# Performance work log

Measured on AMD Instinct MI355X. Metric: run time of the kernel, lower is better.

The kernel has to match this reference:

```python
"""Hybrid autoregressive decoder trunk: interleaved layers alternating multi-head latent attention
(DeepSeek-V3 style, decoupled rotary key) and sliding-window grouped-query attention with learned
attention sinks and ALiBi (gpt-oss style, window 128). Every layer is followed by a squared-ReLU MLP.
Every sub-layer is pre-RMSNorm + adaLN shift/scale/gate from a per-sequence conditioning vector c.
Inputs: x (BATCH, SEQ, D_MODEL) f32, c (BATCH, D_MODEL) f32, positions (BATCH, SEQ) int32.
Output: (BATCH, SEQ, D_MODEL).
"""
import jax, jax.numpy as jnp
from jax import lax
import numpy as np


D_MODEL = 1024
BATCH = 2
SEQ = 8192
DEPTH = 2

N_MIXERS = 2
N_LAYERS_A = (DEPTH + 1) // 2
N_LAYERS_B = DEPTH // 2
MLA_HEADS = 8
QK_NOPE = 128
QK_ROPE = 64
V_DIM = 128
Q_LORA = 384
KV_LORA = 256
ROPE_THETA = 10000.0
SWA_HEADS = 16
SWA_KV_HEADS = 4
SWA_HEAD_DIM = 64
WINDOW = 128
D_FF = 4 * D_MODEL
BLOCK_Q = 128
EPS = 1e-6


def rmsnorm(x, g):
    xf = x.astype(jnp.float32)
    y = xf * lax.rsqrt(jnp.mean(xf * xf, axis=-1, keepdims=True) + EPS)
    return (y * g.astype(jnp.float32)).astype(x.dtype)


def modulate(x, g, shift, scale):
    return rmsnorm(x, g) * (1.0 + scale[:, None, :]) + shift[:, None, :]


def rope(x, positions):
    half = QK_ROPE // 2
    inv_freq = ROPE_THETA ** (-jnp.arange(half, dtype=jnp.float32) / half)
    ang = positions.astype(jnp.float32)[..., None] * inv_freq
    shape = ang.shape[:2] + (1,) * (x.ndim - 3) + (half,)
    cos = jnp.cos(ang).reshape(shape)
    sin = jnp.sin(ang).reshape(shape)
    xf = x.astype(jnp.float32)
    x1, x2 = xf[..., :half], xf[..., half:]
    out = jnp.concatenate([x1 * cos - x2 * sin, x1 * sin + x2 * cos], axis=-1)
    return out.astype(x.dtype)


def alibi_slopes(n_heads):
    return jnp.asarray(2.0 ** (-8.0 * np.arange(1, n_heads + 1) / n_heads), dtype=jnp.float32)


def mla(h, positions, w_dq, g_q, w_uq, w_dkv, g_kv, w_ukv, w_o):
    B, S, _ = h.shape
    H = MLA_HEADS
    cq = rmsnorm(h @ w_dq, g_q)
    q = (cq @ w_uq).reshape(B, S, H, QK_NOPE + QK_ROPE)
    q_nope = q[..., :QK_NOPE]
    q_rope = rope(q[..., QK_NOPE:], positions)
    ckv_kr = h @ w_dkv
    ckv = rmsnorm(ckv_kr[..., :KV_LORA], g_kv)
    k_rope = rope(ckv_kr[..., KV_LORA:], positions)
    kv = (ckv @ w_ukv).reshape(B, S, H, QK_NOPE + V_DIM)
    k_nope, v = kv[..., :QK_NOPE], kv[..., QK_NOPE:]
    scale = (QK_NOPE + QK_ROPE) ** -0.5
    n_blk = S // BLOCK_Q
    qn_blk = q_nope.reshape(B, n_blk, BLOCK_Q, H, QK_NOPE).transpose(1, 0, 2, 3, 4)
    qr_blk = q_rope.reshape(B, n_blk, BLOCK_Q, H, QK_ROPE).transpose(1, 0, 2, 3, 4)
    key_idx = jnp.arange(S)

    def one_block(args):
        i, qn, qr = args
        s = (jnp.einsum('bqhd,bkhd->bhqk', qn, k_nope)
             + jnp.einsum('bqhr,bkr->bhqk', qr, k_rope)).astype(jnp.float32) * scale
        q_idx = i * BLOCK_Q + jnp.arange(BLOCK_Q)
        causal = key_idx[None, :] <= q_idx[:, None]
        s = jnp.where(causal[None, None], s, -jnp.inf)
        p = jax.nn.softmax(s, axis=-1).astype(v.dtype)
        return jnp.einsum('bhqk,bkhd->bqhd', p, v)

    o = lax.map(one_block, (jnp.arange(n_blk), qn_blk, qr_blk))
    o = o.transpose(1, 0, 2, 3, 4).reshape(B, S, H * V_DIM)
    return o @ w_o


def swa(h, w_qkv, b_qkv, sinks, w_o, b_o):
    B, S, _ = h.shape
    Hq, Hk, Dh, W = SWA_HEADS, SWA_KV_HEADS, SWA_HEAD_DIM, WINDOW
    G = Hq // Hk
    qkv = h @ w_qkv + b_qkv
    q = qkv[..., :Hq * Dh]
    k = qkv[..., Hq * Dh:(Hq + Hk) * Dh].reshape(B, S, Hk, Dh)
    v = qkv[..., (Hq + Hk) * Dh:].reshape(B, S, Hk, Dh)
    n_blk = S // W
    qb = q.reshape(B, n_blk, W, Hk, G, Dh)

    def band(t):
        tb = t.reshape(B, n_blk, W, Hk, Dh)
        prev = jnp.pad(tb[:, :-1], ((0, 0), (1, 0), (0, 0), (0, 0), (0, 0)))
        return jnp.concatenate([prev, tb], axis=2)

    kb, vb = band(k), band(v)
    s = jnp.einsum('bnqkgd,bnjkd->bnkgqj', qb, kb).astype(jnp.float32) * (Dh ** -0.5)
    dist = W + jnp.arange(W)[:, None] - jnp.arange(2 * W)[None, :]
    in_window = (dist >= 0) & (dist < W)
    real_key = (jnp.arange(n_blk)[:, None] > 0) | (jnp.arange(2 * W)[None, :] >= W)
    mask = in_window[None] & real_key[:, None, :]
    slopes = alibi_slopes(Hq).reshape(Hk, G)
    s = s - slopes[:, :, None, None] * dist.astype(jnp.float32)
    s = jnp.where(mask[None, :, None, None], s, -jnp.inf)
    sink = sinks.astype(jnp.float32).reshape(Hk, G)[:, :, None]
    m = jnp.maximum(s.max(axis=-1), sink)
    p = jnp.exp(s - m[..., None])
    denom = p.sum(axis=-1) + jnp.exp(sink - m)
    p = (p / denom[..., None]).astype(vb.dtype)
    o = jnp.einsum('bnkgqj,bnjkd->bnqkgd', p, vb).reshape(B, S, Hq * Dh)
    return o @ w_o + b_o


def setup_inputs(seed: int = 0) -> dict:
    key = jax.random.key(seed)
    ks = jax.random.split(key, 24)
    f32 = jnp.float32

    def w(k, shape, fan_in, gain=1.0):
        return jax.random.normal(k, shape, f32) * (gain * fan_in ** -0.5)

    def g(k, shape):
        return 1.0 + 0.05 * jax.random.normal(k, shape, f32)

    A, Bn = N_LAYERS_A, N_LAYERS_B
    x = jax.random.normal(ks[0], (BATCH, SEQ, D_MODEL), f32)
    c = jax.random.normal(ks[1], (BATCH, D_MODEL), f32)
    positions = (jnp.arange(SEQ, dtype=jnp.int32)[None, :]
                 + jax.random.randint(ks[2], (BATCH, 1), 0, 1024, dtype=jnp.int32))
    return {
        'x': x,
        'c': c,
        'positions': positions,
        'w_ada': w(ks[3], (DEPTH, D_MODEL, 6 * D_MODEL), D_MODEL, 0.5),
        'b_ada': 0.02 * jax.random.normal(ks[4], (DEPTH, 6 * D_MODEL), f32),
        'g_mix': g(ks[5], (DEPTH, D_MODEL)),
        'g_mlp': g(ks[6], (DEPTH, D_MODEL)),
        'mla_w_dq': w(ks[7], (A, D_MODEL, Q_LORA), D_MODEL),
        'mla_g_q': g(ks[8], (A, Q_LORA)),
        'mla_w_uq': w(ks[9], (A, Q_LORA, MLA_HEADS * (QK_NOPE + QK_ROPE)), Q_LORA),
        'mla_w_dkv': w(ks[10], (A, D_MODEL, KV_LORA + QK_ROPE), D_MODEL),
        'mla_g_kv': g(ks[11], (A, KV_LORA)),
        'mla_w_ukv': w(ks[12], (A, KV_LORA, MLA_HEADS * (QK_NOPE + V_DIM)), KV_LORA),
        'mla_w_o': w(ks[13], (A, MLA_HEADS * V_DIM, D_MODEL), MLA_HEADS * V_DIM),
        'swa_w_qkv': w(ks[14], (Bn, D_MODEL, (SWA_HEADS + 2 * SWA_KV_HEADS) * SWA_HEAD_DIM), D_MODEL),
        'swa_b_qkv': 0.02 * jax.random.normal(ks[15], (Bn, (SWA_HEADS + 2 * SWA_KV_HEADS) * SWA_HEAD_DIM), f32),
        'swa_sinks': 0.5 * jax.random.normal(ks[16], (Bn, SWA_HEADS), f32),
        'swa_w_o': w(ks[17], (Bn, SWA_HEADS * SWA_HEAD_DIM, D_MODEL), SWA_HEADS * SWA_HEAD_DIM),
        'swa_b_o': 0.02 * jax.random.normal(ks[18], (Bn, D_MODEL), f32),
        'w_ff1': w(ks[19], (DEPTH, D_MODEL, D_FF), D_MODEL),
        'w_ff2': w(ks[20], (DEPTH, D_FF, D_MODEL), D_FF),
        'g_final': g(ks[21], (D_MODEL,)),
    }


def reference(x, c, positions, w_ada, b_ada, g_mix, g_mlp,
              mla_w_dq, mla_g_q, mla_w_uq, mla_w_dkv, mla_g_kv, mla_w_ukv, mla_w_o,
              swa_w_qkv, swa_b_qkv, swa_sinks, swa_w_o, swa_b_o,
              w_ff1, w_ff2, g_final):
    cond = jax.nn.silu(c)
    for i in range(DEPTH):
        mod = cond @ w_ada[i] + b_ada[i]
        sh1, sc1, gt1, sh2, sc2, gt2 = jnp.split(mod, 6, axis=-1)
        h = modulate(x, g_mix[i], sh1, sc1)
        j = i // N_MIXERS
        if i % N_MIXERS == 0:
            y = mla(h, positions, mla_w_dq[j], mla_g_q[j], mla_w_uq[j], mla_w_dkv[j],
                    mla_g_kv[j], mla_w_ukv[j], mla_w_o[j])
        else:
            y = swa(h, swa_w_qkv[j], swa_b_qkv[j], swa_sinks[j], swa_w_o[j], swa_b_o[j])
        x = x + gt1[:, None, :] * y
        h = modulate(x, g_mlp[i], sh2, sc2)
        y = jnp.square(jax.nn.relu(h @ w_ff1[i])) @ w_ff2[i]
        x = x + gt2[:, None, :] * y
    return rmsnorm(x, g_final)
```

## Files before the change

### kernel.hip

```cpp
#include <hip/hip_runtime.h>
#include <cstdio>
#include <cstdint>

typedef unsigned short bf16_t;
constexpr int BATCH = 2, SEQ = 8192, DM = 1024, M = BATCH * SEQ, FF = 4096;
constexpr int QL = 384, KVL = 256, NHM = 8, QKD = 192, VDM = 128;
constexpr int ND = 768;
constexpr int SHQ = 16, SHK = 4, SHD = 64, SWIN = 128;
constexpr float EPS = 1e-6f;
constexpr float LOG2E = 1.4426950408889634f;
constexpr float C2_MLA = 0.07216878364870322f * LOG2E;
constexpr float C2_SWA = 0.125f * LOG2E;

constexpr size_t MiB = 1u << 20;
constexpr size_t WS_CTL = 0, CTL_ZERO_BYTES = 1 * MiB;
constexpr size_t WS_MOD = 1 * MiB;
constexpr size_t WS_BIASD = WS_MOD + 2 * 2 * 6144 * 4;
constexpr size_t WS_BIASU = WS_BIASD + 2 * ND * 4;
constexpr size_t WS_BIASQ = WS_BIASU + 2 * 2 * FF * 4;
constexpr size_t WS_RSTDX = WS_BIASQ + 2 * 1536 * 4;
static_assert(WS_RSTDX + (size_t)M * 4 <= 2 * MiB, "small arrays");
constexpr size_t WS_SSQ1 = 2 * MiB;
constexpr size_t WS_SSQX = 4 * MiB;
constexpr size_t WS_ROPE = 5 * MiB;
// ... 546 lines not shown
}
__device__ __forceinline__ void xcd_barrier_complete(unsigned* bar, unsigned x, unsigned& nloc, unsigned& nx) {
    const unsigned G = gridDim.x * gridDim.y * gridDim.z;
    unsigned sum, cnt, mine, sp = 0u;
    for (;;) {
        sum = 0u; cnt = 0u; mine = 0u;
#pragma unroll
        for (unsigned j = 0; j < 16; ++j) { const unsigned c = xb_ld(&bar[XB_XCNT(j)]); sum += c; cnt += (c > 0u) ? 1u : 0u; mine = (j == x) ? c : mine; }
        if (sum == G) break;
        __builtin_amdgcn_s_sleep(1);
        if ((++sp & 255u) == 0u) { if (xb_ld(&bar[XB_TMO])) break; if (sp > XB_SPIN_CAP) { atomicAdd(&bar[XB_TMO], 1u); break; } }
    }
    nloc = mine > 0u ? mine : 1u; nx = cnt > 0u ? cnt : 1u;
}
__device__ __forceinline__ void xcd_barrier(const XcdBarrier& b) {
    asm volatile("s_waitcnt vmcnt(0)" ::: "memory");
    __syncthreads();
    if (threadIdx.x == 0) {
        unsigned* bar = b.bar;
        __builtin_amdgcn_s_waitcnt(0);
        unsigned nloc = b.st[0], nx = b.st[1];
        if (nloc == 0u) { xcd_barrier_complete(bar, b.x, nloc, nx); b.st[0] = nloc; b.st[1] = nx; }
        const unsigned old = xb_add(&bar[XB_XSUB(b.x)], 1u);
        const unsigned gen = old / nloc;
        if (old + 1u == (gen + 1u) * nloc) {
            __builtin_amdgcn_fence(__ATOMIC_RELEASE, "agent");
            asm volatile("s_waitcnt vmcnt(0)" ::: "memory");
            const unsigned og = xb_add(&bar[XB_TOP], 1u);
            const unsigned tg = og / nx;
            if (og + 1u == (tg + 1u) * nx) xb_add(&bar[XB_TOPGEN], 1u);
            else XB_SPIN(xb_ld(&bar[XB_TOPGEN]) == tg, bar);
            __builtin_amdgcn_fence(__ATOMIC_ACQUIRE, "agent");
            xb_add(&bar[XB_XGEN(b.x)], 1u);
            asm volatile("s_waitcnt vmcnt(0)" ::: "memory");
        } else {
            XB_SPIN(xb_ld(&bar[XB_XGEN(b.x)]) == gen, bar);
            __builtin_amdgcn_fence(__ATOMIC_ACQUIRE, "agent");
            asm volatile("s_waitcnt vmcnt(0)" ::: "memory");
        }
    }
    __syncthreads();
}

__device__ __forceinline__ float wave_sum(float v) {
#pragma unroll
    for (int o = 1; o < 64; o <<= 1) v += __shfl_xor(v, o);
    return v;
}
struct Frame { LAS unsigned char* lds; int tid, lane, wave, vcu, G; };

__device__ __forceinline__ void p0_transpose_item(const Params& p, int id, LAS float* scr, int item, int lane) {
    const int N = w_N(id), K = w_K(id); bf16_t* WT = (bf16_t*)(p.ws + w_off(id));
    const int nblk = N / 32, kb = item / nblk, nb = item % nblk, k0 = 64 * kb, n0 = 32 * nb;
#pragma unroll 4
    for (int i = 0; i < 32; ++i) { const int kk = 2 * i + (lane >> 5); scr[kk * 33 + (lane & 31)] = wsrc(p, id, k0 + kk, n0 + (lane & 31)); }
    LDS_WAIT(); asm volatile("" ::: "memory");
    const int c = lane & 7;
#pragma unroll
    for (int j = 0; j < 4; ++j) { const int n = (lane >> 3) + 8 * j; const LAS float* s = scr + (8 * c) * 33 + n;
        v4u o; o.x = pk2(s[0 * 33], s[1 * 33]); o.y = pk2(s[2 * 33], s[3 * 33]); o.z = pk2(s[4 * 33], s[5 * 33]); o.w = pk2(s[6 * 33], s[7 * 33]);
        *(GAS v4u*)(WT + (size_t)(n0 + n) * K + k0 + 8 * c) = o; }
    LDS_WAIT(); asm volatile("" ::: "memory");
}
template <class VF, class WF> __device__ __forceinline__ float wg_gemv64(Frame& F, int n0, VF vec, WF wfn) {
    LAS float* red = (LAS float*)(F.lds + RING_OFF);
    float a0 = 0.f, a1 = 0.f; const int kb = F.wave * 128;
#pragma unroll 8
    for (int k = 0; k < 128; ++k) { const float w = wfn(kb + k, n0 + F.lane); a0 += vec(0, kb + k) * w; a1 += vec(1, kb + k) * w; }
    red[(F.wave * 2 + 0) * 64 + F.lane] = a0; red[(F.wave * 2 + 1) * 64 + F.lane] = a1;
    __syncthreads();
    float s = 0.f;
    if (F.wave < 2) {
#pragma unroll
        for (int w = 0; w < 8; ++w) s += red[(w * 2 + F.wave) * 64 + F.lane]; }
    __syncthreads();
    return s;
}
__device__ __forceinline__ void p0a(Frame& F, const Params& p) {
    if (F.vcu < 192) { const int l = F.vcu / 96, n0 = (F.vcu % 96) * 64; const float* wa = p.w_ada + (size_t)l * 1024 * 6144;
        const float s = wg_gemv64(F, n0, [&](int b, int k) { const float cv = p.c[b * 1024 + k]; return cv / (1.f + __expf(-cv)); }, [&](int k, int n) { return wa[(size_t)k * 6144 + n]; });
        if (F.wave < 2) ((float*)(p.ws + WS_MOD))[(l * 2 + F.wave) * 6144 + n0 + F.lane] = s + p.b_ada[l * 6144 + n0 + F.lane]; }
    for (int e = F.vcu * 512 + F.tid; e < M * 32; e += F.G * 512) { const int row = e >> 5, i = e & 31; const float inv = powf(10000.f, -(float)i / 32.f); const float ang = (float)p.pos[row] * inv;
        float* r = (float*)(p.ws + WS_ROPE) + (size_t)e * 2; r[0] = cosf(ang); r[1] = sinf(ang); }
    LAS float* scr = (LAS float*)(F.lds + RING_OFF + 8192 + F.wave * 12288);
    const int gw = F.vcu * NWAVES + F.wave, NGW = F.G * NWAVES;
    constexpr int NI_TOTAL = 384 + 288 + 256 + 512 + 2048 + 2048 + 768 + 512 + 2048 + 2048;
    for (int it = gw; it < NI_TOTAL; it += NGW) { int r = it, id = 0;
#pragma unroll 1
        for (; id < 9; ++id) { const int ni = (w_K(id) / 64) * (w_N(id) / 32); if (r < ni) break; r -= ni; }
        p0_transpose_item(p, id, scr, r, F.lane); }
}
__device__ __forceinline__ void p0b(Frame& F, const Params& p) {
    if (F.vcu < 164) { int it = F.vcu; int wid, l, hp, n0; float* dst; const float* addb = nullptr;
        if (it < 12) { wid = 0; l = 0; hp = 0; n0 = it * 64; dst = (float*)(p.ws + WS_BIASD); }
        else if (it < 140) { it -= 12; l = it / 64; wid = l == 0 ? 4 : 8; hp = 3; n0 = (it % 64) * 64; dst = (float*)(p.ws + WS_BIASU) + l * 2 * FF; }
        else { it -= 140; wid = 6; l = 1; hp = 0; n0 = it * 64; dst = (float*)(p.ws + WS_BIASQ); addb = p.swa_b_qkv; }
        const int N = w_N(wid); const float* sh0 = modp(p, l, 0, hp);
        const float s = wg_gemv64(F, n0, [&](int b, int k) { return sh0[b * 6144 + k]; }, [&](int k, int n) { return wsrc(p, wid, k, n); });
        if (F.wave < 2) dst[F.wave * N + n0 + F.lane] = s + (addb ? addb[n0 + F.lane] : 0.f); }
    const int gw = F.vcu * NWAVES + F.wave, NGW = F.G * NWAVES;
    for (int m = gw; m < M; m += NGW) { const int b = m / SEQ;
        const GAS f32x4* xr = (const GAS f32x4*)(p.x + (size_t)m * DM) + F.lane; const f32x4* gm = (const f32x4*)p.g_mix + F.lane; const f32x4* sc = (const f32x4*)modp(p, 0, b, 1) + F.lane;
        f32x4 v[4]; float s = 0.f;
#pragma unroll
        for (int j = 0; j < 4; ++j) { v[j] = xr[64 * j]; s += (v[j].x * v[j].x + v[j].y * v[j].y) + (v[j].z * v[j].z + v[j].w * v[j].w); }
        s = wave_sum(s);
        if (F.lane == 0) ((float*)(p.ws + WS_RSTDX))[m] = 1.f / sqrtf(s * (1.f / DM) + EPS);
        GAS unsigned long long* o8 = (GAS unsigned long long*)((bf16_t*)(p.ws + WS_XN) + (size_t)m * DM) + F.lane;
#pragma unroll
        for (int j = 0; j < 4; ++j) { const f32x4 gs = gm[64 * j] * (sc[64 * j] + 1.f); const f32x4 o = v[j] * gs;
            o8[64 * j] = (unsigned long long)pk2(o.x, o.y) | ((unsigned long long)pk2(o.z, o.w) << 32); } }
}
__device__ __forceinline__ void p_final(Frame& F, const Params& p) {
    const int gw = F.vcu * NWAVES + F.wave, NGW = F.G * NWAVES;
    for (int m = gw; m < M; m += NGW) { const float r = pg8::rstd16((const float*)(p.ws + WS_SSQX) + (size_t)m * 16, 1.f / DM);
        GAS f32x4* xr = (GAS f32x4*)(p.out + (size_t)m * DM) + F.lane; const f32x4* gf = (const f32x4*)p.g_final + F.lane;
#pragma unroll
        for (int j = 0; j < 4; ++j) xr[64 * j] = xr[64 * j] * r * gf[64 * j]; }
}
namespace att {
typedef short bf16x8 __attribute__((ext_vector_type(8)));
typedef short s16x4 __attribute__((ext_vector_type(4)));
typedef float f32x16 __attribute__((ext_vector_type(16)));
typedef unsigned u32x4 __attribute__((ext_vector_type(4)));
#define ATT_SBAR() __builtin_amdgcn_sched_barrier(0)
__device__ __forceinline__ int crow(int r, int hi) { return (r & 3) + 8 * (r >> 2) + 4 * hi; }
__device__ __forceinline__ unsigned cvtpk(float lo, float hi) { unsigned r; asm volatile("v_cvt_pk_bf16_f32 %0, %1, %2" : "=v"(r) : "v"(lo), "v"(hi)); return r; }
template <int NC> __device__ __forceinline__ int v_st(int k, int c) { const int kk = (k & ~0xC) | ((k & 4) << 1) | ((k & 8) >> 1); return ((kk >> 3) * (NC / 32) + (c >> 5)) * 512 + ((kk & 7) * 32 + (c & 31)) * 2; }
__device__ __forceinline__ int v_rd_base(int lane) { return ((lane & 3) << 3) | (((lane >> 2) & 3) << 6) | (((lane >> 4) & 1) << 5) | (((lane >> 5) & 1) << 8); }
__device__ __forceinline__ float rowmax32(const f32x16& p0, const f32x16& p1) {
    float m = p0[0];
#pragma unroll
    for (int r = 1; r < 16; ++r) m = fmaxf(m, p0[r]);
#pragma unroll
    for (int r = 0; r < 16; ++r) m = fmaxf(m, p1[r]);
    auto rr = __builtin_amdgcn_permlane32_swap(__float_as_uint(m), __float_as_uint(m), false, false);
    return fmaxf(__uint_as_float(rr[0]), __uint_as_float(rr[1]));
}
__device__ __forceinline__ float softmax_tile(f32x16& p0, f32x16& p1, float& m_reg, float& l_reg, bf16x8& pa0, bf16x8& pa1, bf16x8& pa2, bf16x8& pa3) {
    const float pmax = rowmax32(p0, p1);
    const float mn = fmaxf(m_reg, pmax); const float alpha = __builtin_amdgcn_exp2f(m_reg - mn); m_reg = mn;
#pragma unroll
    for (int r = 0; r < 16; ++r) { p0[r] = __builtin_amdgcn_exp2f(p0[r] - mn); p1[r] = __builtin_amdgcn_exp2f(p1[r] - mn); }
    float ps = 0.f;
#pragma unroll
    for (int r = 0; r < 16; ++r) ps += p0[r];
#pragma unroll
    for (int r = 0; r < 16; ++r) ps += p1[r];
    { auto rr = __builtin_amdgcn_permlane32_swap(__float_as_uint(ps), __float_as_uint(ps), false, false); ps = __uint_as_float(rr[0]) + __uint_as_float(rr[1]); }
    l_reg = l_reg * alpha + ps;
#define ATT_PK4(P, B_, OUT) do { unsigned a0 = cvtpk(P[B_+0], P[B_+1]), a1 = cvtpk(P[B_+2], P[B_+3]); unsigned b0 = cvtpk(P[B_+4], P[B_+5]), b1 = cvtpk(P[B_+6], P[B_+7]); \
        auto r0 = __builtin_amdgcn_permlane32_swap(a0, b0, false, false); auto r1 = __builtin_amdgcn_permlane32_swap(a1, b1, false, false); \
        u32x4 w = {r0[0], r1[0], r0[1], r1[1]}; OUT = __builtin_bit_cast(bf16x8, w); } while (0)
    ATT_PK4(p0, 0, pa0); ATT_PK4(p0, 8, pa1); ATT_PK4(p1, 0, pa2); ATT_PK4(p1, 8, pa3);
#undef ATT_PK4
    return alpha;
}
#define ATT_TRRD(dst, off) asm volatile("ds_read_b64_tr_b16 %0, %1 offset:%2" : "=&v"(dst) : "v"(vb0), "i"(off) : "memory")
#define ATT_FRAG(l, h) (bf16x8){l[0], l[1], l[2], l[3], h[0], h[1], h[2], h[3]}

namespace mla {
constexpr int KROW = 400, SHM_K = 64 * KROW, SHM_V = 16384, OFF_V = 0, OFF_K = 2 * SHM_V, OFF_WS = OFF_K + 2 * SHM_K, LDS_NEED = OFF_WS + 8 * 256;
template <int VB> __device__ __forceinline__ void pv_tile(f32x16* o, int vb0, bf16x8 pa0, bf16x8 pa1, bf16x8 pa2, bf16x8 pa3) {
#define MLA_PV_D0(d0) do { s16x4 l0, l1, l2, l3, h0, h1, h2, h3; constexpr int b_ = OFF_V + VB * SHM_V + (d0) * 512;     \
        ATT_TRRD(l0, b_); ATT_TRRD(h0, b_ + 2048); ATT_TRRD(l1, b_ + 4096); ATT_TRRD(h1, b_ + 6144); ATT_TRRD(l2, b_ + 8192); ATT_TRRD(h2, b_ + 10240); ATT_TRRD(l3, b_ + 12288); ATT_TRRD(h3, b_ + 14336); \
        asm volatile("s_waitcnt lgkmcnt(0)" ::: "memory"); ATT_SBAR(); \
        o[d0] = __builtin_amdgcn_mfma_f32_32x32x16_bf16(pa0, ATT_FRAG(l0, h0), o[d0], 0, 0, 0); o[d0] = __builtin_amdgcn_mfma_f32_32x32x16_bf16(pa1, ATT_FRAG(l1, h1), o[d0], 0, 0, 0); \
        o[d0] = __builtin_amdgcn_mfma_f32_32x32x16_bf16(pa2, ATT_FRAG(l2, h2), o[d0], 0, 0, 0); o[d0] = __builtin_amdgcn_mfma_f32_32x32x16_bf16(pa3, ATT_FRAG(l3, h3), o[d0], 0, 0, 0); } while (0)
    MLA_PV_D0(0); MLA_PV_D0(1); MLA_PV_D0(2); MLA_PV_D0(3);
#undef MLA_PV_D0
}
// ... 75 lines not shown
      for (int r = 0; r < 16; ++r) { const int c = (r & 3) + 8 * (r >> 2); const int d0_ = dq - c, d1_ = dq - c - 32;
          p0[r] = (unsigned)d0_ < weff ? p0[r] - slope2 * (float)d0_ : NEG; p1[r] = (unsigned)d1_ < weff ? p1[r] - slope2 * (float)d1_ : NEG; } }
    bf16x8 pa0, pa1, pa2, pa3; const float alpha = softmax_tile(p0, p1, m_reg, l_reg, pa0, pa1, pa2, pa3);
    if (__any(alpha < 1.f)) { if (hi == 0) wsf[r32] = alpha; asm volatile("s_waitcnt lgkmcnt(0)" ::: "memory");
#pragma unroll
        for (int d_ = 0; d_ < 2; ++d_)
#pragma unroll
            for (int r = 0; r < 16; ++r) o[d_][r] *= wsf[crow(r, hi)]; }
    ATT_SBAR();
#define SWA_PV_D0(d0) do { s16x4 l0, l1, l2, l3, h0, h1, h2, h3; constexpr int b_ = OFF_V + t * SHM_V + (d0) * 512;     \
    ATT_TRRD(l0, b_); ATT_TRRD(h0, b_ + 1024); ATT_TRRD(l1, b_ + 2048); ATT_TRRD(h1, b_ + 3072); ATT_TRRD(l2, b_ + 4096); ATT_TRRD(h2, b_ + 5120); ATT_TRRD(l3, b_ + 6144); ATT_TRRD(h3, b_ + 7168); \
    asm volatile("s_waitcnt lgkmcnt(0)" ::: "memory"); ATT_SBAR(); \
    o[d0] = __builtin_amdgcn_mfma_f32_32x32x16_bf16(pa0, ATT_FRAG(l0, h0), o[d0], 0, 0, 0); o[d0] = __builtin_amdgcn_mfma_f32_32x32x16_bf16(pa1, ATT_FRAG(l1, h1), o[d0], 0, 0, 0); \
    o[d0] = __builtin_amdgcn_mfma_f32_32x32x16_bf16(pa2, ATT_FRAG(l2, h2), o[d0], 0, 0, 0); o[d0] = __builtin_amdgcn_mfma_f32_32x32x16_bf16(pa3, ATT_FRAG(l3, h3), o[d0], 0, 0, 0); } while (0)
    SWA_PV_D0(0); SWA_PV_D0(1);
#undef SWA_PV_D0
}
__device__ __forceinline__ void unit(int b, int kvh, int qblk, unsigned char* ws, const float* sinks, LAS unsigned char* lds) {
    int tid_ = threadIdx.x; asm volatile("" : "+v"(tid_));
    const int tid = tid_, wid = __builtin_amdgcn_readfirstlane(tid >> 6), lane = tid & 63, r32 = lane & 31, hi = lane >> 5;
    const size_t rowbase = (size_t)b * SEQ; const int q0 = qblk * 64, q0w = q0 + (wid & 1) * 32, hq = kvh * 4 + (wid >> 1), kbase = q0 - 128;
    const bf16_t* Kh = (const bf16_t*)(ws + WS_K1) + rowbase * 256 + kvh * 64; const bf16_t* Vh = (const bf16_t*)(ws + WS_V1) + rowbase * 256 + kvh * 64;
#pragma unroll
    for (int i = 0; i < 3; ++i) { const int e = tid + 512 * i, row = e >> 3, ch = e & 7; int key = kbase + row; key = key < 0 ? 0 : key;
        const bf16x8 kv = *(const bf16x8*)(Kh + (size_t)key * 256 + ch * 8), vv = *(const bf16x8*)(Vh + (size_t)key * 256 + ch * 8);
        *(LAS bf16x8*)(lds + OFF_K + row * KROW + ch * 16) = kv; *(LAS bf16x8*)(lds + OFF_V + (row >> 6) * SHM_V + v_st<64>(row & 63, ch * 8)) = vv; }
    bf16x8 qr[4];
    { const bf16_t* Qw = (const bf16_t*)(ws + WS_Q1) + (rowbase + q0w + r32) * 1024 + hq * 64 + hi * 8;
#pragma unroll
      for (int d0 = 0; d0 < 4; ++d0) qr[d0] = *(const bf16x8*)(Qw + d0 * 16); }
    const int vb0 = (int)(uintptr_t)(lds + OFF_V) + v_rd_base(lane);
    LAS float* wsf = (LAS float*)(lds + OFF_WS) + wid * 64;
    const float slope2 = __builtin_amdgcn_exp2f(-0.5f * (float)(hq + 1)) * LOG2E;
    float m_reg = sinks[hq] * LOG2E, l_reg = 1.f; f32x16 o[2] = {};
    const int qpos = q0w + r32; const unsigned weff = (unsigned)(qpos + 1 < SWIN ? qpos + 1 : SWIN);
    __syncthreads();
    tile<0>(o, m_reg, l_reg, qr, lds, wsf, vb0, r32, hi, qpos, kbase, weff, slope2); tile<1>(o, m_reg, l_reg, qr, lds, wsf, vb0, r32, hi, qpos, kbase, weff, slope2); tile<2>(o, m_reg, l_reg, qr, lds, wsf, vb0, r32, hi, qpos, kbase, weff, slope2);
    if (hi == 0) wsf[32 + r32] = l_reg; asm volatile("s_waitcnt lgkmcnt(0)" ::: "memory");
    bf16_t* Ow = (bf16_t*)(ws + WS_O) + (rowbase + q0w) * 1024 + hq * 64;
#pragma unroll
    for (int r = 0; r < 16; ++r) { const int orow = crow(r, hi); const float rl = __builtin_amdgcn_rcpf(wsf[32 + orow]);
#pragma unroll
        for (int d0 = 0; d0 < 2; ++d0) { const float v = o[d0][r] * rl; const float vn = __shfl_xor(v, 1);
            if ((r32 & 1) == 0) *(unsigned*)(Ow + (size_t)orow * 1024 + d0 * 32 + r32) = cvtpk(v, vn); } }
    __syncthreads();
}
__device__ __forceinline__ void phase(int vcu, int G, unsigned char* ws, const float* sinks, LAS unsigned char* lds) {
    for (int u = vcu; u < BATCH * SHK * (SEQ / 64); u += G) { const int bk = u >> 7; unit(bk >> 2, bk & 3, u & 127, ws, sinks, lds); }
}
}
}
#define FAST_ATTN_MLA() do { unsigned char* ws_ = ld_params(ka).ws; att::mla::phase(F.vcu, ws_, F.lds + RING_OFF); } while (0)
#define FAST_ATTN_SWA() do { const Params p_ = ld_params(ka); att::swa::phase(F.vcu, F.G, p_.ws, p_.swa_sinks, F.lds + RING_OFF); } while (0)
struct Args { Params p; int ph_lo, ph_hi, li, pad; };
typedef const __attribute__((address_space(4))) Args* KArgs;
__device__ __forceinline__ Params ld_params(KArgs ka) { asm volatile("" : "+s"(ka)); Params p;
    const __attribute__((address_space(4))) unsigned long long* s = (const __attribute__((address_space(4))) unsigned long long*)ka; unsigned long long* d = (unsigned long long*)&p;
#pragma unroll
    for (int i = 0; i < (int)(sizeof(Params) / 8); ++i) d[i] = s[i];
    return p; }
__global__ void __launch_bounds__(NWAVES * 64, 2) mega(Args args) {
    extern __shared__ __attribute__((aligned(16))) unsigned char lds[];
    KArgs ka = (KArgs)__builtin_amdgcn_kernarg_segment_ptr();
    Frame F;
    F.lds = (LAS unsigned char*)lds;
    volatile LAS unsigned* MISC = (volatile LAS unsigned*)(F.lds + MISC_OFF);
    F.tid = threadIdx.x; F.lane = F.tid & 63; F.wave = __builtin_amdgcn_readfirstlane(F.tid >> 6);
#define REFRESH_F() do { int t_ = threadIdx.x; asm volatile("" : "+v"(t_)); F.tid = t_; F.lane = t_ & 63; } while (0)
    F.G = gridDim.x; { const int bx = blockIdx.x; F.vcu = (F.G % 8 == 0) ? (bx % 8) * (F.G / 8) + bx / 8 : bx; }
    for (int u = F.tid; u < (LDS_BYTES - LDSCTL_OFF) / 4; u += NWAVES * 64) ((LAS unsigned*)(F.lds + LDSCTL_OFF))[u] = 0u;
    __syncthreads();
    const int lo = args.ph_lo, hi = args.ph_hi;
    XcdBarrier bar = xcd_barrier_post((unsigned*)(ld_params(ka).ws + WS_CTL) + CW_BAR + args.li * XCD_BAR_WORDS, MISC + 8);
#ifndef PHASE_ON
#define PHASE_ON(k) true
#endif
#define IN(k) (PHASE_ON(k) && lo <= (k) && (k) < hi)
#define SEAM(k) do { if (IN(k) && IN((k) + 1)) xcd_barrier(bar); } while (0)
    if (IN(0)) { const Params p = ld_params(ka); REFRESH_F(); p0a(F, p); SEAM(0); }
    if (IN(1)) { const Params p = ld_params(ka); REFRESH_F(); p0b(F, p); SEAM(1); }
    if (IN(2)) { unsigned char* ws = ld_params(ka).ws; pg8::Gemm g{(const bf16_t*)(ws + WS_XN), (const bf16_t*)(ws + WS_WD), 1024, ND, 1024}; pg8::StaticOrder S; S.init(M, ND, F.G, (int)blockIdx.x);
        pg8::gemm_phase<pg8::EpiDown, false>(F.lds + RING_OFF, g, S, pg8::EpiDown{ws}); SEAM(2); }
    if (IN(3)) {
        { unsigned char* ws = ld_params(ka).ws; pg8::Gemm g{(const bf16_t*)(ws + WS_RAW), (const bf16_t*)(ws + WS_WUQ), ND, 1536, QL}; pg8::StaticOrder S; S.init(M, 1536, F.G, (int)blockIdx.x);
          pg8::gemm_phase<pg8::EpiQ, true>(F.lds + RING_OFF, g, S, pg8::EpiQ{ws}); }
        { unsigned char* ws = ld_params(ka).ws; pg8::Gemm g{(const bf16_t*)(ws + WS_RAW) + 384, (const bf16_t*)(ws + WS_WUKV), ND, 2048, KVL}; pg8::StaticOrder S; S.init(M, 2048, F.G, (int)(F.G - 1 - blockIdx.x));
          pg8::gemm_phase<pg8::EpiKV, true>(F.lds + RING_OFF, g, S, pg8::EpiKV{ws}); }
        SEAM(3); }
    if (IN(4)) { FAST_ATTN_MLA(); SEAM(4); }
#pragma unroll 1
    for (int l = 0; l < 2; ++l) {
        const int pb = l == 0 ? 5 : 10;
        if (IN(pb)) { const Params p = ld_params(ka); unsigned char* ws = p.ws;
            pg8::Gemm g{(const bf16_t*)(ws + WS_O), (const bf16_t*)(ws + (l == 0 ? WS_WO0 : WS_WO1)), 1024, 1024, 1024}; pg8::StaticOrder S; S.init(M, 1024, F.G, (int)blockIdx.x);
            pg8::EpiRes E{l == 0 ? p.x : p.out, p.out, modp(p, l, 0, 2), l == 0 ? nullptr : p.swa_b_o, p.g_mlp + l * 1024, modp(p, l, 0, 4), ws};
            pg8::gemm_phase<pg8::EpiRes, false>(F.lds + RING_OFF, g, S, E); SEAM(pb); }
        if (IN(pb + 1)) { unsigned char* ws = ld_params(ka).ws;
            pg8::Gemm g{(const bf16_t*)(ws + WS_XN), (const bf16_t*)(ws + (l == 0 ? WS_W10 : WS_W11)), 1024, FF, 1024}; pg8::StaticOrder S; S.init(M, FF, F.G, (int)blockIdx.x);
            pg8::EpiUp E{(const float*)(ws + WS_BIASU) + l * 2 * FF, ws};
            pg8::gemm_phase<pg8::EpiUp, true>(F.lds + RING_OFF, g, S, E); SEAM(pb + 1); }
        if (IN(pb + 2)) { const Params p = ld_params(ka); unsigned char* ws = p.ws;
            pg8::Gemm g{(const bf16_t*)(ws + WS_H), (const bf16_t*)(ws + (l == 0 ? WS_W20 : WS_W21)), FF, 1024, FF}; pg8::StaticOrder S; S.init(M, 1024, F.G, (int)blockIdx.x);
            pg8::EpiRes E{p.out, p.out, modp(p, l, 0, 5), nullptr, l == 0 ? p.g_mix + 1024 : nullptr, l == 0 ? modp(p, 1, 0, 1) : nullptr, ws};
            pg8::gemm_phase<pg8::EpiRes, false>(F.lds + RING_OFF, g, S, E); SEAM(pb + 2); }
        if (l == 0) {
            if (IN(8)) { unsigned char* ws = ld_params(ka).ws; pg8::Gemm g{(const bf16_t*)(ws + WS_XN), (const bf16_t*)(ws + WS_WQKV), 1024, 1536, 1024}; pg8::StaticOrder S; S.init(M, 1536, F.G, (int)blockIdx.x);
                pg8::gemm_phase<pg8::EpiQKV1, true>(F.lds + RING_OFF, g, S, pg8::EpiQKV1{ws}); SEAM(8); }
            if (IN(9)) { FAST_ATTN_SWA(); SEAM(9); }
        }
    }
    if (IN(13)) { const Params p = ld_params(ka); REFRESH_F(); p_final(F, p); }
#undef IN
#undef SEAM
}

static Params make_params(void* const* d_in, void* d_out, void* d_ws) {
    Params p{};
    p.x = (const float*)d_in[0]; p.c = (const float*)d_in[1]; p.pos = (const int*)d_in[2];
    p.w_ada = (const float*)d_in[3]; p.b_ada = (const float*)d_in[4]; p.g_mix = (const float*)d_in[5]; p.g_mlp = (const float*)d_in[6];
    p.w_dq = (const float*)d_in[7]; p.g_q = (const float*)d_in[8]; p.w_uq = (const float*)d_in[9]; p.w_dkv = (const float*)d_in[10];
    p.g_kv = (const float*)d_in[11]; p.w_ukv = (const float*)d_in[12]; p.mla_w_o = (const float*)d_in[13];
    p.swa_w_qkv = (const float*)d_in[14]; p.swa_b_qkv = (const float*)d_in[15]; p.swa_sinks = (const float*)d_in[16];
    p.swa_w_o = (const float*)d_in[17]; p.swa_b_o = (const float*)d_in[18]; p.w_ff1 = (const float*)d_in[19]; p.w_ff2 = (const float*)d_in[20];
    p.g_final = (const float*)d_in[21];
    p.out = (float*)d_out; p.ws = (unsigned char*)d_ws;
    return p;
}
#ifndef NO_NAIVE
template <class E> static void ngemm(hipStream_t st, const Params& p, size_t a_off, int lda, int wid, E e) {
    nv::gemm<E><<<dim3(w_N(wid) / 64, M / 64), 256, 0, st>>>((const bf16_t*)(p.ws + a_off), (const bf16_t*)(p.ws + w_off(wid)), lda, w_N(wid), w_K(wid), 0, e);
}
static void naive_phase(int ph, const Params& p, hipStream_t stream) {
    switch (ph) {
    case 0: for (int id = 0; id < 10; ++id) nv::wconv<<<(unsigned)(((size_t)w_N(id) * w_K(id) + 255) / 256), 256, 0, stream>>>(p, id, 0);
            nv::mod<<<96, 256, 0, stream>>>(p); nv::rope<<<M * 32 / 256, 256, 0, stream>>>(p); break;
    case 1: nv::bias<<<82, 256, 0, stream>>>(p); nv::prep0<<<M / 4, 256, 0, stream>>>(p); break;
    case 2: ngemm(stream, p, WS_XN, 1024, 0, nv::E1{p}); nv::ssq1<<<M / 4, 256, 0, stream>>>(p); break;
    case 3: ngemm(stream, p, WS_RAW, ND, 1, nv::E2q{p}); ngemm(stream, p, WS_RAW + 384 * 2, ND, 2, nv::E2kv{p}); break;
    case 4: nv::attn<false><<<BATCH * NHM * SEQ / 4, 256, 0, stream>>>(p); break;
    case 5: ngemm(stream, p, WS_O, 1024, 3, nv::E4{p, 0, 0}); nv::ssqx<<<M / 4, 256, 0, stream>>>(p); break;
    case 6: ngemm(stream, p, WS_XN, 1024, 4, nv::E5{p, 0, 0}); break;
    case 7: ngemm(stream, p, WS_H, FF, 5, nv::E6{p, 0, 0}); nv::ssqx<<<M / 4, 256, 0, stream>>>(p); break;
    case 8: ngemm(stream, p, WS_XN, 1024, 6, nv::E7{p}); break;
    case 9: nv::attn<true><<<BATCH * SHQ * SEQ / 4, 256, 0, stream>>>(p); break;
    case 10: ngemm(stream, p, WS_O, 1024, 7, nv::E4{p, 1, 0}); nv::ssqx<<<M / 4, 256, 0, stream>>>(p); break;
    case 11: ngemm(stream, p, WS_XN, 1024, 8, nv::E5{p, 1, 0}); break;
    case 12: ngemm(stream, p, WS_H, FF, 9, nv::E6{p, 1, 0}); nv::ssqx<<<M / 4, 256, 0, stream>>>(p); break;
    default: nv::final_norm<<<M / 4, 256, 0, stream>>>(p); break;
    }
}
#endif
extern "C" void kernel_launch(void* const* d_in, const int* in_sizes, int n_in, void* d_out, int out_size, void* d_ws, size_t ws_size, hipStream_t stream) {
    static int grid = 0;
    if (grid == 0) {
        if (n_in != 22 || in_sizes[0] != M * DM || out_size != M * DM || ws_size < WS_END) {
            fprintf(stderr, "kernel_launch: unexpected shapes (n_in %d, in0 %d, out %d, ws %zu)\n", n_in, n_in > 0 ? in_sizes[0] : -1, out_size, ws_size); grid = -1; return; }
        int dev = 0, cus = 0, per_cu = 0;
        if (hipGetDevice(&dev) != hipSuccess || hipDeviceGetAttribute(&cus, hipDeviceAttributeMultiprocessorCount, dev) != hipSuccess) { grid = -1; return; }
        if (hipFuncSetAttribute((const void*)mega, hipFuncAttributeMaxDynamicSharedMemorySize, LDS_BYTES) != hipSuccess) { fprintf(stderr, "kernel_launch: hipFuncSetAttribute failed\n"); grid = -1; return; }
        if (hipOccupancyMaxActiveBlocksPerMultiprocessor(&per_cu, (const void*)mega, NWAVES * 64, LDS_BYTES) != hipSuccess || per_cu < 1)
            fprintf(stderr, "kernel_launch: note: occupancy query reports %d workgroups per CU\n", per_cu);
// ... 21 lines not shown
```

Before: 1.551 ms.

## Vectorize prologue weight transpose, adaLN gemv, bias folds, norms and final RMSNorm

The weight-transpose prologue now loads source rows as float4 per lane (scaling by norm gains inline) instead of scalar wsrc calls. The adaLN GEMV is vectorized with float4 weights and shuffle reductions. Bias-fold GEMVs now read the already-transposed bf16 weights one output per wave, replacing per-block scalar loops. The input RMSNorm and the final RMSNorm each process four rows per wave for more memory-level parallelism, and RoPE uses sincosf with a hoisted frequency. A REPEAT_PH debug macro is also added for timing individual phases (off by default).

```diff
diff --git a/kernel.hip b/kernel.hip
--- a/kernel.hip
+++ b/kernel.hip
@@ -622,8 +622,28 @@
 __device__ __forceinline__ void p0_transpose_item(const Params& p, int id, LAS float* scr, int item, int lane) {
     const int N = w_N(id), K = w_K(id); bf16_t* WT = (bf16_t*)(p.ws + w_off(id));
     const int nblk = N / 32, kb = item / nblk, nb = item % nblk, k0 = 64 * kb, n0 = 32 * nb;
+    const float* src = nullptr; int ld = 0; const float* ksc = nullptr;
+    switch (id) {
+    case 0: if (n0 < 384) { src = p.w_dq + n0; ld = 384; } else if (n0 < 640) { src = p.w_dkv + (n0 - 384); ld = 320; } break;
+    case 1: if (n0 % 192 < 128) { src = p.w_uq + n0; ld = 1536; ksc = p.g_q; } break;
+    case 2: src = p.w_ukv + n0; ld = 2048; ksc = p.g_kv; break;
+    case 3: src = p.mla_w_o + n0; ld = 1024; break;
+    case 4: src = p.w_ff1 + n0; ld = FF; break;
+    case 5: src = p.w_ff2 + n0; ld = 1024; break;
+    case 6: src = p.swa_w_qkv + n0; ld = 1536; break;
+    case 7: src = p.swa_w_o + n0; ld = 1024; break;
+    case 8: src = p.w_ff1 + (size_t)1024 * FF + n0; ld = FF; break;
+    default: src = p.w_ff2 + (size_t)FF * 1024 + n0; ld = 1024; break;
+    }
+    if (src) { const int kk8 = lane >> 3, n4 = (lane & 7) * 4; f32x4 v[8];
+#pragma unroll
+        for (int i = 0; i < 8; ++i) v[i] = *(const f32x4*)(src + (size_t)(k0 + kk8 + 8 * i) * ld + n4);
+#pragma unroll
+        for (int i = 0; i < 8; ++i) { const int kk = kk8 + 8 * i; const float sc = ksc ? ksc[k0 + kk] : 1.f; LAS float* d = scr + kk * 33 + n4;
+            d[0] = v[i].x * sc; d[1] = v[i].y * sc; d[2] = v[i].z * sc; d[3] = v[i].w * sc; } }
+    else {
 #pragma unroll 4
-    for (int i = 0; i < 32; ++i) { const int kk = 2 * i + (lane >> 5); scr[kk * 33 + (lane & 31)] = wsrc(p, id, k0 + kk, n0 + (lane & 31)); }
+        for (int i = 0; i < 32; ++i) { const int kk = 2 * i + (lane >> 5); scr[kk * 33 + (lane & 31)] = wsrc(p, id, k0 + kk, n0 + (lane & 31)); } }
     LDS_WAIT(); asm volatile("" ::: "memory");
     const int c = lane & 7;
 #pragma unroll
@@ -632,26 +652,26 @@
         *(GAS v4u*)(WT + (size_t)(n0 + n) * K + k0 + 8 * c) = o; }
     LDS_WAIT(); asm volatile("" ::: "memory");
 }
-template <class VF, class WF> __device__ __forceinline__ float wg_gemv64(Frame& F, int n0, VF vec, WF wfn) {
-    LAS float* red = (LAS float*)(F.lds + RING_OFF);
-    float a0 = 0.f, a1 = 0.f; const int kb = F.wave * 128;
+__device__ __forceinline__ void p0a(Frame& F, const Params& p) {
+    if (F.vcu < 192) {
+        const int l = F.vcu / 96, n0 = (F.vcu % 96) * 64, kq = F.lane >> 4, c4 = (F.lane & 15) * 4; const float* wa = p.w_ada + (size_t)l * 1024 * 6144 + n0 + c4;
+        f32x4 a0 = {0.f, 0.f, 0.f, 0.f}, a1 = {0.f, 0.f, 0.f, 0.f}; const int kb = F.wave * 128 + kq;
 #pragma unroll 8
-    for (int k = 0; k < 128; ++k) { const float w = wfn(kb + k, n0 + F.lane); a0 += vec(0, kb + k) * w; a1 += vec(1, kb + k) * w; }
-    red[(F.wave * 2 + 0) * 64 + F.lane] = a0; red[(F.wave * 2 + 1) * 64 + F.lane] = a1;
-    __syncthreads();
-    float s = 0.f;
-    if (F.wave < 2) {
-#pragma unroll
-        for (int w = 0; w < 8; ++w) s += red[(w * 2 + F.wave) * 64 + F.lane]; }
-    __syncthreads();
-    return s;
-}
-__device__ __forceinline__ void p0a(Frame& F, const Params& p) {
-    if (F.vcu < 192) { const int l = F.vcu / 96, n0 = (F.vcu % 96) * 64; const float* wa = p.w_ada + (size_t)l * 1024 * 6144;
-        const float s = wg_gemv64(F, n0, [&](int b, int k) { const float cv = p.c[b * 1024 + k]; return cv / (1.f + __expf(-cv)); }, [&](int k, int n) { return wa[(size_t)k * 6144 + n]; });
-        if (F.wave < 2) ((float*)(p.ws + WS_MOD))[(l * 2 + F.wave) * 6144 + n0 + F.lane] = s + p.b_ada[l * 6144 + n0 + F.lane]; }
-    for (int e = F.vcu * 512 + F.tid; e < M * 32; e += F.G * 512) { const int row = e >> 5, i = e & 31; const float inv = powf(10000.f, -(float)i / 32.f); const float ang = (float)p.pos[row] * inv;
-        float* r = (float*)(p.ws + WS_ROPE) + (size_t)e * 2; r[0] = cosf(ang); r[1] = sinf(ang); }
+        for (int i = 0; i < 32; ++i) { const int k = kb + 4 * i; const f32x4 w = *(const f32x4*)(wa + (size_t)k * 6144);
+            const float c0 = p.c[k], c1 = p.c[1024 + k]; a0 = a0 + w * (c0 / (1.f + __expf(-c0))); a1 = a1 + w * (c1 / (1.f + __expf(-c1))); }
+#pragma unroll
+        for (int j = 0; j < 4; ++j) { a0[j] += __shfl_xor(a0[j], 16); a0[j] += __shfl_xor(a0[j], 32); a1[j] += __shfl_xor(a1[j], 16); a1[j] += __shfl_xor(a1[j], 32); }
+        LAS float* red = (LAS float*)(F.lds + RING_OFF);
+        if (kq == 0) { *(LAS f32x4*)(red + (F.wave * 2 + 0) * 64 + c4) = a0; *(LAS f32x4*)(red + (F.wave * 2 + 1) * 64 + c4) = a1; }
+        __syncthreads();
+        if (F.tid < 128) { const int b = F.tid >> 6, col = F.tid & 63; float s = 0.f;
+#pragma unroll
+            for (int w = 0; w < 8; ++w) s += red[(w * 2 + b) * 64 + col];
+            ((float*)(p.ws + WS_MOD))[(l * 2 + b) * 6144 + n0 + col] = s + p.b_ada[l * 6144 + n0 + col]; }
+        __syncthreads(); }
+    { const int i = F.tid & 31; const float inv = powf(10000.f, -(float)i / 32.f);
+      for (int e = F.vcu * 512 + F.tid; e < M * 32; e += F.G * 512) { const float ang = (float)p.pos[e >> 5] * inv; float sn, cs; sincosf(ang, &sn, &cs);
+          float2* r = (float2*)(p.ws + WS_ROPE) + (size_t)e; *r = make_float2(cs, sn); } }
     LAS float* scr = (LAS float*)(F.lds + RING_OFF + 8192 + F.wave * 12288);
     const int gw = F.vcu * NWAVES + F.wave, NGW = F.G * NWAVES;
     constexpr int NI_TOTAL = 384 + 288 + 256 + 512 + 2048 + 2048 + 768 + 512 + 2048 + 2048;
@@ -660,33 +680,60 @@
         for (; id < 9; ++id) { const int ni = (w_K(id) / 64) * (w_N(id) / 32); if (r < ni) break; r -= ni; }
         p0_transpose_item(p, id, scr, r, F.lane); }
 }
+__device__ __forceinline__ float dot8(const v4u& w, const f32x4& s0, const f32x4& s1) {
+    return (__uint_as_float(w.x << 16) * s0.x + __uint_as_float(w.x & 0xffff0000u) * s0.y) + (__uint_as_float(w.y << 16) * s0.z + __uint_as_float(w.y & 0xffff0000u) * s0.w)
+         + (__uint_as_float(w.z << 16) * s1.x + __uint_as_float(w.z & 0xffff0000u) * s1.y) + (__uint_as_float(w.w << 16) * s1.z + __uint_as_float(w.w & 0xffff0000u) * s1.w);
+}
 __device__ __forceinline__ void p0b(Frame& F, const Params& p) {
-    if (F.vcu < 164) { int it = F.vcu; int wid, l, hp, n0; float* dst; const float* addb = nullptr;
-        if (it < 12) { wid = 0; l = 0; hp = 0; n0 = it * 64; dst = (float*)(p.ws + WS_BIASD); }
-        else if (it < 140) { it -= 12; l = it / 64; wid = l == 0 ? 4 : 8; hp = 3; n0 = (it % 64) * 64; dst = (float*)(p.ws + WS_BIASU) + l * 2 * FF; }
-        else { it -= 140; wid = 6; l = 1; hp = 0; n0 = it * 64; dst = (float*)(p.ws + WS_BIASQ); addb = p.swa_b_qkv; }
-        const int N = w_N(wid); const float* sh0 = modp(p, l, 0, hp);
-        const float s = wg_gemv64(F, n0, [&](int b, int k) { return sh0[b * 6144 + k]; }, [&](int k, int n) { return wsrc(p, wid, k, n); });
-        if (F.wave < 2) dst[F.wave * N + n0 + F.lane] = s + (addb ? addb[n0 + F.lane] : 0.f); }
     const int gw = F.vcu * NWAVES + F.wave, NGW = F.G * NWAVES;
-    for (int m = gw; m < M; m += NGW) { const int b = m / SEQ;
-        const GAS f32x4* xr = (const GAS f32x4*)(p.x + (size_t)m * DM) + F.lane; const f32x4* gm = (const f32x4*)p.g_mix + F.lane; const f32x4* sc = (const f32x4*)modp(p, 0, b, 1) + F.lane;
-        f32x4 v[4]; float s = 0.f;
-#pragma unroll
-        for (int j = 0; j < 4; ++j) { v[j] = xr[64 * j]; s += (v[j].x * v[j].x + v[j].y * v[j].y) + (v[j].z * v[j].z + v[j].w * v[j].w); }
-        s = wave_sum(s);
-        if (F.lane == 0) ((float*)(p.ws + WS_RSTDX))[m] = 1.f / sqrtf(s * (1.f / DM) + EPS);
-        GAS unsigned long long* o8 = (GAS unsigned long long*)((bf16_t*)(p.ws + WS_XN) + (size_t)m * DM) + F.lane;
-#pragma unroll
-        for (int j = 0; j < 4; ++j) { const f32x4 gs = gm[64 * j] * (sc[64 * j] + 1.f); const f32x4 o = v[j] * gs;
-            o8[64 * j] = (unsigned long long)pk2(o.x, o.y) | ((unsigned long long)pk2(o.z, o.w) << 32); } }
+    for (int o = gw; o < ND + 2 * FF + 1536; o += NGW) { int n = o, wid, l, hp; float* dst; int dstride; const float* addb = nullptr;
+        if (n < ND) { wid = 0; l = 0; hp = 0; dst = (float*)(p.ws + WS_BIASD); dstride = ND; }
+        else if (n < ND + FF) { n -= ND; wid = 4; l = 0; hp = 3; dst = (float*)(p.ws + WS_BIASU); dstride = FF; }
+        else if (n < ND + 2 * FF) { n -= ND + FF; wid = 8; l = 1; hp = 3; dst = (float*)(p.ws + WS_BIASU) + 2 * FF; dstride = FF; }
+        else { n -= ND + 2 * FF; wid = 6; l = 1; hp = 0; dst = (float*)(p.ws + WS_BIASQ); dstride = 1536; addb = p.swa_b_qkv; }
+        const v4u* wr = (const v4u*)((const bf16_t*)(p.ws + w_off(wid)) + (size_t)n * 1024) + F.lane; const float* sh = modp(p, l, 0, hp) + F.lane * 8;
+        const v4u w0 = wr[0], w1 = wr[64];
+        float s0 = dot8(w0, *(const f32x4*)sh, *(const f32x4*)(sh + 4)) + dot8(w1, *(const f32x4*)(sh + 512), *(const f32x4*)(sh + 516));
+        float s1 = dot8(w0, *(const f32x4*)(sh + 6144), *(const f32x4*)(sh + 6148)) + dot8(w1, *(const f32x4*)(sh + 6144 + 512), *(const f32x4*)(sh + 6144 + 516));
+        s0 = wave_sum(s0); s1 = wave_sum(s1);
+        if (F.lane == 0) { const float ab = addb ? addb[n] : 0.f; dst[n] = s0 + ab; dst[dstride + n] = s1 + ab; } }
+    for (int m0 = gw * 4; m0 < M; m0 += NGW * 4) { const int b = m0 / SEQ; const f32x4* gm = (const f32x4*)p.g_mix + F.lane; const f32x4* sc = (const f32x4*)modp(p, 0, b, 1) + F.lane;
+        f32x4 v[4][4]; float s[4];
+#pragma unroll
+        for (int r = 0; r < 4; ++r) { const GAS f32x4* xr = (const GAS f32x4*)(p.x + (size_t)(m0 + r) * DM) + F.lane;
+#pragma unroll
+            for (int j = 0; j < 4; ++j) v[r][j] = xr[64 * j]; }
+#pragma unroll
+        for (int r = 0; r < 4; ++r) { s[r] = 0.f;
+#pragma unroll
+            for (int j = 0; j < 4; ++j) s[r] += (v[r][j].x * v[r][j].x + v[r][j].y * v[r][j].y) + (v[r][j].z * v[r][j].z + v[r][j].w * v[r][j].w); }
+#pragma unroll
+        for (int o = 1; o < 64; o <<= 1) {
+#pragma unroll
+            for (int r = 0; r < 4; ++r) s[r] += __shfl_xor(s[r], o); }
+        if (F.lane < 4) ((float*)(p.ws + WS_RSTDX))[m0 + F.lane] = __builtin_amdgcn_rsqf((F.lane == 0 ? s[0] : F.lane == 1 ? s[1] : F.lane == 2 ? s[2] : s[3]) * (1.f / DM) + EPS);
+        f32x4 gs[4];
+#pragma unroll
+        for (int j = 0; j < 4; ++j) gs[j] = gm[64 * j] * (sc[64 * j] + 1.f);
+#pragma unroll
+        for (int r = 0; r < 4; ++r) { GAS unsigned long long* o8 = (GAS unsigned long long*)((bf16_t*)(p.ws + WS_XN) + (size_t)(m0 + r) * DM) + F.lane;
+#pragma unroll
+            for (int j = 0; j < 4; ++j) { const f32x4 o = v[r][j] * gs[j]; o8[64 * j] = (unsigned long long)pk2(o.x, o.y) | ((unsigned long long)pk2(o.z, o.w) << 32); } } }
 }
 __device__ __forceinline__ void p_final(Frame& F, const Params& p) {
-    const int gw = F.vcu * NWAVES + F.wave, NGW = F.G * NWAVES;
-    for (int m = gw; m < M; m += NGW) { const float r = pg8::rstd16((const float*)(p.ws + WS_SSQX) + (size_t)m * 16, 1.f / DM);
-        GAS f32x4* xr = (GAS f32x4*)(p.out + (size_t)m * DM) + F.lane; const f32x4* gf = (const f32x4*)p.g_final + F.lane;
-#pragma unroll
-        for (int j = 0; j < 4; ++j) xr[64 * j] = xr[64 * j] * r * gf[64 * j]; }
+    const int gw = F.vcu * NWAVES + F.wave, NGW = F.G * NWAVES; const f32x4* gf = (const f32x4*)p.g_final + F.lane;
+    f32x4 g4[4];
+#pragma unroll
+    for (int j = 0; j < 4; ++j) g4[j] = gf[64 * j];
+    for (int m0 = gw * 4; m0 < M; m0 += NGW * 4) { f32x4 v[4][4]; float r[4];
+#pragma unroll
+        for (int q = 0; q < 4; ++q) { const GAS f32x4* xr = (const GAS f32x4*)(p.out + (size_t)(m0 + q) * DM) + F.lane; r[q] = pg8::rstd16((const float*)(p.ws + WS_SSQX) + (size_t)(m0 + q) * 16, 1.f / DM);
+#pragma unroll
+            for (int j = 0; j < 4; ++j) v[q][j] = xr[64 * j]; }
+#pragma unroll
+        for (int q = 0; q < 4; ++q) { GAS f32x4* xo = (GAS f32x4*)(p.out + (size_t)(m0 + q) * DM) + F.lane;
+#pragma unroll
+            for (int j = 0; j < 4; ++j) xo[64 * j] = v[q][j] * r[q] * g4[j]; } }
 }
 namespace att {
 typedef short bf16x8 __attribute__((ext_vector_type(8)));
@@ -868,6 +915,9 @@
 }
 #define FAST_ATTN_MLA() do { unsigned char* ws_ = ld_params(ka).ws; att::mla::phase(F.vcu, ws_, F.lds + RING_OFF); } while (0)
 #define FAST_ATTN_SWA() do { const Params p_ = ld_params(ka); att::swa::phase(F.vcu, F.G, p_.ws, p_.swa_sinks, F.lds + RING_OFF); } while (0)
+#ifndef REPEAT_PH
+#define REPEAT_PH (-1)
+#endif
 struct Args { Params p; int ph_lo, ph_hi, li, pad; };
 typedef const __attribute__((address_space(4))) Args* KArgs;
 __device__ __forceinline__ Params ld_params(KArgs ka) { asm volatile("" : "+s"(ka)); Params p;
@@ -893,8 +943,8 @@
 #endif
 #define IN(k) (PHASE_ON(k) && lo <= (k) && (k) < hi)
 #define SEAM(k) do { if (IN(k) && IN((k) + 1)) xcd_barrier(bar); } while (0)
-    if (IN(0)) { const Params p = ld_params(ka); REFRESH_F(); p0a(F, p); SEAM(0); }
-    if (IN(1)) { const Params p = ld_params(ka); REFRESH_F(); p0b(F, p); SEAM(1); }
+    if (IN(0)) { const Params p = ld_params(ka); REFRESH_F(); p0a(F, p); if (REPEAT_PH == 0) { xcd_barrier(bar); p0a(F, p); } SEAM(0); }
+    if (IN(1)) { const Params p = ld_params(ka); REFRESH_F(); p0b(F, p); if (REPEAT_PH == 1) { xcd_barrier(bar); p0b(F, p); } SEAM(1); }
     if (IN(2)) { unsigned char* ws = ld_params(ka).ws; pg8::Gemm g{(const bf16_t*)(ws + WS_XN), (const bf16_t*)(ws + WS_WD), 1024, ND, 1024}; pg8::StaticOrder S; S.init(M, ND, F.G, (int)blockIdx.x);
         pg8::gemm_phase<pg8::EpiDown, false>(F.lds + RING_OFF, g, S, pg8::EpiDown{ws}); SEAM(2); }
     if (IN(3)) {
@@ -903,7 +953,7 @@
         { unsigned char* ws = ld_params(ka).ws; pg8::Gemm g{(const bf16_t*)(ws + WS_RAW) + 384, (const bf16_t*)(ws + WS_WUKV), ND, 2048, KVL}; pg8::StaticOrder S; S.init(M, 2048, F.G, (int)(F.G - 1 - blockIdx.x));
           pg8::gemm_phase<pg8::EpiKV, true>(F.lds + RING_OFF, g, S, pg8::EpiKV{ws}); }
         SEAM(3); }
-    if (IN(4)) { FAST_ATTN_MLA(); SEAM(4); }
+    if (IN(4)) { FAST_ATTN_MLA(); if (REPEAT_PH == 4) { xcd_barrier(bar); FAST_ATTN_MLA(); } SEAM(4); }
 #pragma unroll 1
     for (int l = 0; l < 2; ++l) {
         const int pb = l == 0 ? 5 : 10;
@@ -914,7 +964,7 @@
         if (IN(pb + 1)) { unsigned char* ws = ld_params(ka).ws;
             pg8::Gemm g{(const bf16_t*)(ws + WS_XN), (const bf16_t*)(ws + (l == 0 ? WS_W10 : WS_W11)), 1024, FF, 1024}; pg8::StaticOrder S; S.init(M, FF, F.G, (int)blockIdx.x);
             pg8::EpiUp E{(const float*)(ws + WS_BIASU) + l * 2 * FF, ws};
-            pg8::gemm_phase<pg8::EpiUp, true>(F.lds + RING_OFF, g, S, E); SEAM(pb + 1); }
+            pg8::gemm_phase<pg8::EpiUp, true>(F.lds + RING_OFF, g, S, E); if (REPEAT_PH == 6 && l == 0) { xcd_barrier(bar); pg8::gemm_phase<pg8::EpiUp, true>(F.lds + RING_OFF, g, S, E); } SEAM(pb + 1); }
         if (IN(pb + 2)) { const Params p = ld_params(ka); unsigned char* ws = p.ws;
             pg8::Gemm g{(const bf16_t*)(ws + WS_H), (const bf16_t*)(ws + (l == 0 ? WS_W20 : WS_W21)), FF, 1024, FF}; pg8::StaticOrder S; S.init(M, 1024, F.G, (int)blockIdx.x);
             pg8::EpiRes E{p.out, p.out, modp(p, l, 0, 5), nullptr, l == 0 ? p.g_mix + 1024 : nullptr, l == 0 ? modp(p, 1, 0, 1) : nullptr, ws};
@@ -922,7 +972,7 @@
         if (l == 0) {
             if (IN(8)) { unsigned char* ws = ld_params(ka).ws; pg8::Gemm g{(const bf16_t*)(ws + WS_XN), (const bf16_t*)(ws + WS_WQKV), 1024, 1536, 1024}; pg8::StaticOrder S; S.init(M, 1536, F.G, (int)blockIdx.x);
                 pg8::gemm_phase<pg8::EpiQKV1, true>(F.lds + RING_OFF, g, S, pg8::EpiQKV1{ws}); SEAM(8); }
-            if (IN(9)) { FAST_ATTN_SWA(); SEAM(9); }
+            if (IN(9)) { FAST_ATTN_SWA(); if (REPEAT_PH == 9) { xcd_barrier(bar); FAST_ATTN_SWA(); } SEAM(9); }
         }
     }
     if (IN(13)) { const Params p = ld_params(ka); REFRESH_F(); p_final(F, p); }
```

New measurement: 1.445 ms. 6.8% less time.
